# Kernel tuning notes

Hardware: AMD Instinct MI355X
Metric: run time of the kernel (lower is better)

The kernel has to match this reference:

```python
"""Interleaved hybrid backbone for a flow-matching generator over latent tokens.

Layer i uses token mixer (i mod 2): 0 -> multi-scale pooling mixer (PoolFormer style),
1 -> multi-head latent attention (DeepSeek-V3 style, low-rank q/kv, decoupled 2-D axial
rotary key). Every layer is followed by a dense SwiGLU FFN. Every sub-layer uses sandwich
RMSNorm with adaLN shift/scale/gate from SiLU(c) (latent) or SiLU(c_ctx) (context).
Context tokens are an un-noised prefix through the same weights: they read only context,
while latent tokens read context + latent.

Inputs:  x (BATCH, SEQ, D_MODEL), c (BATCH, D_MODEL), ctx (BATCH, CTX_LEN, D_MODEL),
         c_ctx (D_MODEL,), plus per-layer parameters.
Output:  latent stream (BATCH, SEQ, D_MODEL).
"""
import jax, jax.numpy as jnp
from jax import lax

D_MODEL = 2048
BATCH = 2
SEQ = 8192
DEPTH = 4

GRID_W = 64
CTX_LEN = 256
N_MIXERS = 2
N_POOL_LAYERS = (DEPTH + 1) // 2
N_MLA_LAYERS = DEPTH // 2
POOL_WINDOWS = (2, 4, 8, 16)
POOL_GROUPS = len(POOL_WINDOWS)
POOL_GW = D_MODEL // POOL_GROUPS
N_HEADS = 16
Q_LORA = 512
KV_LORA = 512
QK_NOPE = 128
ROPE_DIM = 64
AXIS_DIM = ROPE_DIM // 2
V_DIM = 128
QK_DIM = QK_NOPE + ROPE_DIM
ATTN_SCALE = QK_DIM ** -0.5
ROPE_BASE = 10000.0
Q_BLOCK = 128
D_FF = ((8 * D_MODEL // 3 + 255) // 256) * 256
RMS_EPS = 1e-6
N_MOD = 6


def rmsnorm(x, g):
    xf = x.astype(jnp.float32)
    xf = xf * lax.rsqrt(jnp.mean(xf * xf, axis=-1, keepdims=True) + RMS_EPS)
    return (xf * g.astype(jnp.float32)).astype(x.dtype)


def modulate(h, shift, scale):
    return h * (1.0 + scale) + shift


def swiglu(u, w1, w3, w2):
    return (jax.nn.silu(u @ w1) * (u @ w3)) @ w2


def axial_rope_tables(L):
    """cos/sin of shape (L, 2, AXIS_DIM//2): axis 0 = row angles, axis 1 = column angles."""
    rows = L // GRID_W
    row = jnp.repeat(jnp.arange(rows, dtype=jnp.float32), GRID_W)
    col = jnp.tile(jnp.arange(GRID_W, dtype=jnp.float32), rows)
    inv = ROPE_BASE ** (-jnp.arange(0, AXIS_DIM, 2, dtype=jnp.float32) / AXIS_DIM)
    ang = jnp.stack([row[:, None] * inv, col[:, None] * inv], axis=1)
    return jnp.cos(ang), jnp.sin(ang)


def apply_axial_rope(x, cos, sin):
    """x: (B, L, [H,] ROPE_DIM); first half of dims rotated by row, second by column."""
    extra = x.ndim - 3
    half = AXIS_DIM // 2
    xs = x.reshape(x.shape[:-1] + (2, 2, half))
    bshape = (cos.shape[0],) + (1,) * extra + (2, half)
    c = cos.reshape(bshape).astype(x.dtype)
    s = sin.reshape(bshape).astype(x.dtype)
    x1, x2 = xs[..., 0, :], xs[..., 1, :]
    out = jnp.stack([x1 * c - x2 * s, x2 * c + x1 * s], axis=-2)
    return out.reshape(x.shape)


def pool_mixer(u, w, scale):
    """Multi-scale centred mean pooling minus identity, per-group linear map, channel scale.
    u: (B, L, D); w: (G, GW, GW); scale: (D,)."""
    B, L, D = u.shape
    t = jnp.arange(L)
    uf = u.astype(jnp.float32)
    csum = jnp.concatenate([jnp.zeros((B, 1, D), jnp.float32), lax.cumsum(uf, axis=1)], axis=1)
    outs = []
    for g, win in enumerate(POOL_WINDOWS):
        lo = jnp.clip(t - win // 2, 0, L)
        hi = jnp.clip(t + win // 2, 0, L)
        cs_g = csum[..., g * POOL_GW:(g + 1) * POOL_GW]
        cnt = (hi - lo).astype(jnp.float32)[None, :, None]
        outs.append((cs_g[:, hi] - cs_g[:, lo]) / cnt - uf[..., g * POOL_GW:(g + 1) * POOL_GW])
    pooled = jnp.stack(outs, axis=2).astype(u.dtype)
    y = jnp.einsum('blgc,gcd->blgd', pooled, w).reshape(B, L, D)
    return y * scale


def mla_queries(u, w_dq, q_norm, w_uq):
    B, L, _ = u.shape
    q = (rmsnorm(u @ w_dq, q_norm) @ w_uq).reshape(B, L, N_HEADS, QK_DIM)
    return q[..., :QK_NOPE], q[..., QK_NOPE:]


def mla_keys_values(u, w_dkv, kv_norm, w_ukv):
    B, L, _ = u.shape
    ckv = u @ w_dkv
    c_kv, k_rope = ckv[..., :KV_LORA], ckv[..., KV_LORA:]
    kv = (rmsnorm(c_kv, kv_norm) @ w_ukv).reshape(B, L, N_HEADS, QK_NOPE + V_DIM)
    return kv[..., :QK_NOPE], k_rope, kv[..., QK_NOPE:]


def attend(q_nope, q_rope, k_nope, k_rope, v):
    """q_*: (B, Q, H, .); k_nope, v: (B, K, H, .); k_rope shared over heads: (B, K, ROPE_DIM)."""
    s = jnp.einsum('bqhd,bkhd->bhqk', q_nope, k_nope) + jnp.einsum('bqhr,bkr->bhqk', q_rope, k_rope)
    p = jax.nn.softmax(s.astype(jnp.float32) * ATTN_SCALE, axis=-1).astype(v.dtype)
    return jnp.einsum('bhqk,bkhd->bqhd', p, v)


def blocked_attention(q_nope, q_rope, k_nope, k_rope, v):
    """Dense bidirectional attention swept over 128-query blocks."""
    B, L = q_nope.shape[:2]
    nb = L // Q_BLOCK

    def blocks(a):
        return jnp.moveaxis(a.reshape((B, nb, Q_BLOCK) + a.shape[2:]), 1, 0)

    out = lax.map(lambda qs: attend(qs[0], qs[1], k_nope, k_rope, v), (blocks(q_nope), blocks(q_rope)))
    return jnp.moveaxis(out, 0, 1).reshape(B, L, N_HEADS * V_DIM)


def mla_mixer(u, uc, cos, sin, w_dqkv, q_norm, w_uq, kv_norm, w_ukv, w_o, ctx_out):
    w_dq, w_dkv = w_dqkv[:, :Q_LORA], w_dqkv[:, Q_LORA:]
    qn, qr = mla_queries(u, w_dq, q_norm, w_uq)
    kn, kr, v = mla_keys_values(u, w_dkv, kv_norm, w_ukv)
    qr = apply_axial_rope(qr, cos, sin)
    kr = apply_axial_rope(kr, cos, sin)
    kn_c, kr_c, v_c = mla_keys_values(uc, w_dkv, kv_norm, w_ukv)
    k_nope = jnp.concatenate([kn_c, kn], axis=1)
    k_rope = jnp.concatenate([kr_c, kr], axis=1)
    vv = jnp.concatenate([v_c, v], axis=1)
    y = blocked_attention(qn, qr, k_nope, k_rope, vv) @ w_o
    yc = None
    if ctx_out:
        B, C = uc.shape[:2]
        qn_c, qr_c = mla_queries(uc, w_dq, q_norm, w_uq)
        yc = attend(qn_c, qr_c, kn_c, kr_c, v_c).reshape(B, C, N_HEADS * V_DIM) @ w_o
    return y, yc


def setup_inputs(seed: int = 0) -> dict:
    key = jax.random.key(seed)
    ks = jax.random.split(key, 18)
    D = D_MODEL

    def nrm(k, shape, scale):
        return jax.random.normal(k, shape, jnp.float32) * scale

    return {
        "x": nrm(ks[0], (BATCH, SEQ, D), 1.0),
        "c": nrm(ks[1], (BATCH, D), 1.0),
        "ctx": nrm(ks[2], (BATCH, CTX_LEN, D), 1.0),
        "c_ctx": nrm(ks[3], (D,), 1.0),
        "ada_w": nrm(ks[4], (DEPTH, D, N_MOD * D), 0.5 * D ** -0.5),
        "ada_b": nrm(ks[5], (DEPTH, N_MOD * D), 0.01),
        "norm_g": 1.0 + nrm(ks[6], (DEPTH, 4, D), 0.05),
        "pool_w": nrm(ks[7], (N_POOL_LAYERS, POOL_GROUPS, POOL_GW, POOL_GW), POOL_GW ** -0.5),
        "pool_scale": 1.0 + nrm(ks[8], (N_POOL_LAYERS, D), 0.1),
        "mla_w_dqkv": nrm(ks[9], (N_MLA_LAYERS, D, Q_LORA + KV_LORA + ROPE_DIM), D ** -0.5),
        "mla_q_norm": 1.0 + nrm(ks[10], (N_MLA_LAYERS, Q_LORA), 0.05),
        "mla_w_uq": nrm(ks[11], (N_MLA_LAYERS, Q_LORA, N_HEADS * QK_DIM), Q_LORA ** -0.5),
        "mla_kv_norm": 1.0 + nrm(ks[12], (N_MLA_LAYERS, KV_LORA), 0.05),
        "mla_w_ukv": nrm(ks[13], (N_MLA_LAYERS, KV_LORA, N_HEADS * (QK_NOPE + V_DIM)), KV_LORA ** -0.5),
        "mla_w_o": nrm(ks[14], (N_MLA_LAYERS, N_HEADS * V_DIM, D), (N_HEADS * V_DIM) ** -0.5),
        "ffn_w1": nrm(ks[15], (DEPTH, D, D_FF), D ** -0.5),
        "ffn_w3": nrm(ks[16], (DEPTH, D, D_FF), D ** -0.5),
        "ffn_w2": nrm(ks[17], (DEPTH, D_FF, D), D_FF ** -0.5),
    }


def reference(x, c, ctx, c_ctx, ada_w, ada_b, norm_g, pool_w, pool_scale, mla_w_dqkv, mla_q_norm,
              mla_w_uq, mla_kv_norm, mla_w_ukv, mla_w_o, ffn_w1, ffn_w3, ffn_w2):
    L = x.shape[1]
    cos, sin = axial_rope_tables(L)
    s_lat = jax.nn.silu(c)[:, None, :]
    s_ctx = jax.nn.silu(c_ctx)[None, None, :]
    h, hc = x, ctx
    for i in range(DEPTH):
        ctx_out = i < DEPTH - 1
        use_pool = i % N_MIXERS == 0
        j = i // N_MIXERS
        mod = jnp.split(s_lat @ ada_w[i] + ada_b[i], N_MOD, axis=-1)
        mod_c = jnp.split(s_ctx @ ada_w[i] + ada_b[i], N_MOD, axis=-1)
        u = modulate(rmsnorm(h, norm_g[i, 0]), mod[0], mod[1])
        if use_pool:
            y = pool_mixer(u, pool_w[j], pool_scale[j])
            if ctx_out:
                uc = modulate(rmsnorm(hc, norm_g[i, 0]), mod_c[0], mod_c[1])
                yc = pool_mixer(uc, pool_w[j], pool_scale[j])
        else:
            uc = modulate(rmsnorm(hc, norm_g[i, 0]), mod_c[0], mod_c[1])
            y, yc = mla_mixer(u, uc, cos, sin, mla_w_dqkv[j], mla_q_norm[j], mla_w_uq[j],
                              mla_kv_norm[j], mla_w_ukv[j], mla_w_o[j], ctx_out)
        h = h + mod[2] * rmsnorm(y, norm_g[i, 1])
        u = modulate(rmsnorm(h, norm_g[i, 2]), mod[3], mod[4])
        h = h + mod[5] * rmsnorm(swiglu(u, ffn_w1[i], ffn_w3[i], ffn_w2[i]), norm_g[i, 3])
        if ctx_out:
            hc = hc + mod_c[2] * rmsnorm(yc, norm_g[i, 1])
            uc = modulate(rmsnorm(hc, norm_g[i, 2]), mod_c[3], mod_c[4])
            hc = hc + mod_c[5] * rmsnorm(swiglu(uc, ffn_w1[i], ffn_w3[i], ffn_w2[i]), norm_g[i, 3])
    return h
```

## Files before the change

### kernel.hip

```cpp
#include <hip/hip_runtime.h>
#include <cstdio>
#include <cstdint>

#ifndef MK_PER_PHASE
#define MK_PER_PHASE 0
#endif

#ifndef PROBE_DBL
#define PROBE_DBL 0
#endif
#define LAS __attribute__((address_space(3)))
#define GAS __attribute__((address_space(1)))
typedef unsigned short bf16_t;
typedef short bf16x8 __attribute__((ext_vector_type(8)));
typedef short s16x4 __attribute__((ext_vector_type(4)));
typedef float f32x4 __attribute__((ext_vector_type(4)));
typedef float f32x2 __attribute__((ext_vector_type(2)));
typedef float f32x16 __attribute__((ext_vector_type(16)));
typedef unsigned u32x4 __attribute__((ext_vector_type(4)));
typedef unsigned u32x2 __attribute__((ext_vector_type(2)));

constexpr int D = 2048, SEQ = 8192, NB = 2, CTXL = 256, TL = NB * SEQ, TC = NB * CTXL, T = TL + TC;
constexpr int DFF = 5632, NH = 16, QKD = 192, NOPE = 128, ROPED = 64, VD = 128, QL = 512, KVL = 512;
constexpr int NDQKV = 1280;
// ... 184 lines not shown
            for (int m = 0; m < 4; ++m) { const int row = row0 + ai * HALF + m * 16; float gv[8];
#pragma unroll
                for (int n = 0; n < 2; ++n)
#pragma unroll
                    for (int j = 0; j < 4; ++j) { const float a = acc[ai][0][m][n][j], b = acc[ai][1][m][n][j]; gv[n * 4 + j] = a * __builtin_amdgcn_rcpf(1.f + __expf(-a)) * b; }
                u32x4 w; w.x = cvt_pk_bf16(gv[0], gv[1]); w.y = cvt_pk_bf16(gv[2], gv[3]); w.z = cvt_pk_bf16(gv[4], gv[5]); w.w = cvt_pk_bf16(gv[6], gv[7]);
                *(u32x4*)(O + (size_t)row * ldc + col0) = w; }
    }
};
struct EpiUp {
    bf16_t* Q; bf16_t* KV; const float* ssq_q; const float* ssq_kv;
    __device__ __forceinline__ int a_off(int pn) const { return pn < NQ / BM ? 0 : QL; }
    __device__ __forceinline__ void operator()(const f32x4 (&acc)[2][2][4][2], const Unit& u, int wr, int wc, int fr, int fq) const {
        const bool isq = u.pn < NQ / BM; const int ldc = isq ? NQ : NKV; bf16_t* O = isq ? Q : KV; const float* ssq = isq ? ssq_q : ssq_kv;
        const int row0 = u.pm * BM + wr * 64 + fr, col0 = (isq ? u.pn : u.pn - NQ / BM) * BM + wc * 32 + 8 * fq;
#pragma unroll
        for (int ai = 0; ai < 2; ++ai)
#pragma unroll
            for (int m = 0; m < 4; ++m) { const int row = row0 + ai * HALF + m * 16; bf16_t* rowp = O + (size_t)row * ldc + col0;
                const f32x4 sa = *(const f32x4*)(ssq + (size_t)row * 8), sb = *(const f32x4*)(ssq + (size_t)row * 8 + 4);
                const float rs = __builtin_amdgcn_rsqf((((sa[0] + sa[1]) + (sa[2] + sa[3])) + ((sb[0] + sb[1]) + (sb[2] + sb[3]))) * (1.f / 512.f) + RMS_EPS);
#pragma unroll
                for (int bj = 0; bj < 2; ++bj) { const f32x4 v0 = acc[ai][bj][m][0] * rs, v1 = acc[ai][bj][m][1] * rs;
                    u32x4 w; w.x = cvt_pk_bf16(v0[0], v0[1]); w.y = cvt_pk_bf16(v0[2], v0[3]); w.z = cvt_pk_bf16(v1[0], v1[1]); w.w = cvt_pk_bf16(v1[2], v1[3]);
                    *(u32x4*)(rowp + bj * HALF) = w; } }
    }
};
}
namespace att {
constexpr int QBLK = 32, KVBLK = 64;
constexpr float SCALE = 0.07216878364870322f;
constexpr float THR = 8.f;
#ifndef ATT_SDEPTH
#define ATT_SDEPTH 1
#endif
constexpr int SDEPTH = ATT_SDEPTH;
constexpr int SHM_V = KVBLK * VD * 2, SHM_K = KVBLK * QKD * 2;
constexpr int LDS_BYTES = 2 * SHM_V + 2 * SHM_K + NWAVES * 64 * 4;
// ... 226 lines not shown
    float rli[16];
#pragma unroll
    for (int r = 0; r < 16; ++r) rli[r] = __builtin_amdgcn_rcpf(li_l[crow(r, hi)]);
    bf16_t* Ow = U.Ob + (size_t)(wid * QBLK) * D;
#pragma unroll
    for (int r = 0; r < 16; ++r) { const int orow = crow(r, hi);
#pragma unroll
        for (int d0 = 0; d0 < 4; ++d0) Ow[(size_t)orow * D + d0 * 32 + r32] = (bf16_t)(cvt_pk_bf16(o[d0][r] * rli[r], 0.f) & 0xffffu); }
    TILE_BAR();
#undef KROW
#undef DMA
#undef TILE_BAR
#undef RESC2
}

__device__ __forceinline__ void attn_unit3(const Unit& U, const bf16_t* __restrict__ KR, const float* __restrict__ ropetab, LAS unsigned char* lds) {
    int tid = threadIdx.x; asm volatile("" : "+v"(tid));
    const int wid = __builtin_amdgcn_readfirstlane(tid >> 6), lane = tid & 63, r32 = lane & 31, hi = lane >> 5, half = wid >> 2;
    LAS float* wsf = (LAS float*)(lds + 3 * SLOT) + wid * 64; LAS float* li_l = wsf; LAS float* al_l = wsf + 32;
    float m_reg = -1e30f, l_reg = 0; f32x16 o[4] = {}; bf16x8 qr[12];
    const bf16_t* Qw = U.Qb + (size_t)(wid * QBLK + r32) * NQ + hi * 8;
#pragma unroll
    for (int d0 = 0; d0 < 12; ++d0) qr[d0] = *reinterpret_cast<const bf16x8*>(Qw + d0 * 16);
    if (U.qpos0 >= 0) { const int t = U.qpos0 + wid * QBLK + r32, pr = t >> 6, pc = t & 63;
        rope8(qr[8], qr[9], ropetab + (pr * 16 + hi * 8) * 2); rope8(qr[10], qr[11], ropetab + (pc * 16 + hi * 8) * 2); }
    unsigned von[2], vov[2], vor;
#pragma unroll
    for (int i = 0; i < 2; ++i) { const int p = (wid * 2 + i) * 64 + lane;
        { const int row = p >> 4, c = (p & 15) ^ (row & 15); von[i] = (unsigned)(row * (NKV * 2) + c * 16); }
        { const int sub = p >> 5, within = p & 31, kk = (sub >> 2) * 8 + (within >> 2), k = (kk & ~0xC) | ((kk & 4) << 1) | ((kk & 8) >> 1), c = (sub & 3) * 32 + (within & 3) * 8; vov[i] = (unsigned)(k * (NKV * 2) + NOPE * 2 + c * 2); } }
// ... 113 lines not shown
    unsigned sum, cnt, mine, sp = 0u;
    for (;;) {
        sum = 0u; cnt = 0u; mine = 0u;
#pragma unroll
        for (unsigned j = 0; j < 16; ++j) { const unsigned c = xb_ld(&bar[XB_XCNT(j)]); sum += c; cnt += (c > 0u) ? 1u : 0u; mine = (j == x) ? c : mine; }
        if (sum == G) break;
        __builtin_amdgcn_s_sleep(1);
        if ((++sp & 255u) == 0u) { if (xb_ld(&bar[XB_TMO])) break; if (sp > XB_SPIN_CAP) { atomicAdd(&bar[XB_TMO], 1u); break; } }
    }
    nloc = mine > 0u ? mine : 1u; nx = cnt > 0u ? cnt : 1u;
}
__device__ __forceinline__ void xcd_barrier(const XcdBarrier& b) {
    asm volatile("s_waitcnt vmcnt(0)" ::: "memory");
    __syncthreads();
    if (threadIdx.x == 0) {
        unsigned* bar = b.bar;
        __builtin_amdgcn_s_waitcnt(0);
        unsigned nloc = b.st[0], nx = b.st[1];
        if (nloc == 0u) { xcd_barrier_complete(bar, b.x, nloc, nx); b.st[0] = nloc; b.st[1] = nx; }
        const unsigned old = xb_add(&bar[XB_XSUB(b.x)], 1u);
        const unsigned gen = old / nloc;
        if (old + 1u == (gen + 1u) * nloc) {
            __builtin_amdgcn_fence(__ATOMIC_RELEASE, "agent");
            asm volatile("s_waitcnt vmcnt(0)" ::: "memory");
            const unsigned og = xb_add(&bar[XB_TOP], 1u);
            const unsigned tg = og / nx;
            if (og + 1u == (tg + 1u) * nx) xb_add(&bar[XB_TOPGEN], 1u);
            else XB_SPIN(xb_ld(&bar[XB_TOPGEN]) == tg, bar);
            __builtin_amdgcn_fence(__ATOMIC_ACQUIRE, "agent");
            xb_add(&bar[XB_XGEN(b.x)], 1u);
            asm volatile("s_waitcnt vmcnt(0)" ::: "memory");
        } else {
            XB_SPIN(xb_ld(&bar[XB_XGEN(b.x)]) == gen, bar);
            __builtin_amdgcn_fence(__ATOMIC_ACQUIRE, "agent");
            asm volatile("s_waitcnt vmcnt(0)" ::: "memory");
        }
    }
    __syncthreads();
}

#define LDS_WAIT() asm volatile("s_waitcnt lgkmcnt(0)" ::: "memory")
__device__ __forceinline__ void tr_item(const float* __restrict__ W, int ldw, int k0, int n0, bf16_t* __restrict__ WT, int ldt, int drow0, const float* __restrict__ ksc, const float* __restrict__ nsc, LAS float* scr, int lane) {
    const float ns = nsc ? nsc[n0 + (lane & 31)] : 1.f;
    float v[32];
    const float* wp = W + (size_t)(k0 + (lane >> 5)) * ldw + n0 + (lane & 31);
#pragma unroll
    for (int i = 0; i < 32; ++i) v[i] = wp[(size_t)(2 * i) * ldw];
    if (ksc) {
#pragma unroll
        for (int i = 0; i < 32; ++i) v[i] *= ksc[k0 + 2 * i + (lane >> 5)]; }
#pragma unroll
    for (int i = 0; i < 32; ++i) scr[(2 * i + (lane >> 5)) * 33 + (lane & 31)] = v[i] * ns;
    LDS_WAIT(); asm volatile("" ::: "memory");
    const int c = lane & 7;
#pragma unroll
    for (int j = 0; j < 4; ++j) { const int n = (lane >> 3) + 8 * j; const LAS float* s = scr + (8 * c) * 33 + n;
        u32x4 o; o.x = cvt_pk_bf16(s[0 * 33], s[1 * 33]); o.y = cvt_pk_bf16(s[2 * 33], s[3 * 33]); o.z = cvt_pk_bf16(s[4 * 33], s[5 * 33]); o.w = cvt_pk_bf16(s[6 * 33], s[7 * 33]);
        *(u32x4*)(WT + (size_t)(drow0 + n) * ldt + k0 + 8 * c) = o; }
    LDS_WAIT(); asm volatile("" ::: "memory");
}

constexpr int I_F = (D / 64) * (DFF / 32);
// ... 18 lines not shown
    constexpr int I_UQ = (QL / 64) * (NQ / 32), I_UKV = (KVL / 64) * (NKV / 32);
    constexpr int I_O = (D / 64) * (D / 32);
    constexpr int N_FFN = 12 * I_F, N_POOL = 8 * I_P, N_DQ = 2 * I_DQ, N_UQ = 2 * I_UQ, N_UKV = 2 * I_UKV, N_O = 2 * I_O;
    constexpr int NITEMS = N_FFN + N_POOL + N_DQ + N_UQ + N_UKV + N_O;
    for (int it = gw; it < NITEMS; it += ngw) {
        int r = it;
        if (r < N_FFN) { ffn_item(I.w1, I.w3, I.w2, W13, W2, r / (3 * I_F), r % (3 * I_F), scr, lane); continue; }
        r -= N_FFN;
        if (r < N_POOL) { const int jg = r / I_P, item = r % I_P, j = jg >> 2, g = jg & 3, nblk = 512 / 32, kb = item / nblk, nb = item % nblk;
            tr_item(I.pool_w + (size_t)jg * 512 * 512, 512, kb * 64, nb * 32, WPOOL + (size_t)j * D * 512, 512, g * 512 + nb * 32, nullptr, I.pool_scale + j * D + g * 512, scr, lane); continue; }
        r -= N_POOL;
        if (r < N_DQ) { const int j = r / I_DQ, item = r % I_DQ, nblk = 1088 / 32, kb = item / nblk, nb = item % nblk;
            tr_item(I.w_dqkv + (size_t)j * D * 1088, 1088, kb * 64, nb * 32, WDQKV + (size_t)j * NDQKV * D, D, nb * 32, nullptr, nullptr, scr, lane); continue; }
        r -= N_DQ;
        if (r < N_UQ) { const int j = r / I_UQ, item = r % I_UQ, nblk = NQ / 32, kb = item / nblk, nb = item % nblk;
            tr_item(I.w_uq + (size_t)j * QL * NQ, NQ, kb * 64, nb * 32, WUP + (size_t)j * NUP * 512, 512, nb * 32, I.q_norm + j * QL, nullptr, scr, lane); continue; }
        r -= N_UQ;
        if (r < N_UKV) { const int j = r / I_UKV, item = r % I_UKV, nblk = NKV / 32, kb = item / nblk, nb = item % nblk;
            tr_item(I.w_ukv + (size_t)j * KVL * NKV, NKV, kb * 64, nb * 32, WUP + (size_t)j * NUP * 512, 512, NQ + nb * 32, I.kv_norm + j * KVL, nullptr, scr, lane); continue; }
        r -= N_UKV;
        { const int j = r / I_O, item = r % I_O, nblk = D / 32, kb = item / nblk, nb = item % nblk;
            tr_item(I.w_o + (size_t)j * D * D, D, kb * 64, nb * 32, WO + (size_t)j * D * D, D, nb * 32, nullptr, nullptr, scr, lane); }
    }
    { constexpr int PER = (NDQKV - 1088) * D / 8;
        for (int i = gtid; i < 2 * PER; i += ngt) { const int j = i / PER, q = i % PER; *(u32x4*)(WDQKV + (size_t)j * NDQKV * D + (size_t)1088 * D + (size_t)q * 8) = (u32x4){0u, 0u, 0u, 0u}; } }
    if (gtid < 128 * 16) { const int pos = gtid >> 4, f = gtid & 15; const float inv = powf(10000.f, -(float)(2 * f) / 32.f), ang = (float)pos * inv;
        float* tab = (float*)(ws + WS_ROPE); tab[gtid * 2] = cosf(ang); tab[gtid * 2 + 1] = sinf(ang); }
    { float* MODP = (float*)(ws + WS_G); constexpr int NSTRIP = NMOD / 256, KLEN = D / KSPL;
        for (int task = gw; task < 4 * NSTRIP * KSPL; task += ngw) { const int ks = task % KSPL, st = (task / KSPL) % NSTRIP, l = task / (KSPL * NSTRIP), k0 = ks * KLEN;
            float sv[3][2];
#pragma unroll
            for (int h = 0; h < 2; ++h) { const int k = k0 + h * 64 + lane; const float c0 = I.c[k], c1 = I.c[D + k], c2 = I.c_ctx[k];
                sv[0][h] = c0 / (1.f + __expf(-c0)); sv[1][h] = c1 / (1.f + __expf(-c1)); sv[2][h] = c2 / (1.f + __expf(-c2)); }
            const float* wp = I.ada_w + ((size_t)l * D + k0) * NMOD + st * 256 + lane * 4;
            f32x4 a0 = {0.f, 0.f, 0.f, 0.f}, a1 = a0, a2 = a0;
#pragma unroll
            for (int h = 0; h < 2; ++h)
#pragma unroll 8
                for (int kk = 0; kk < 64; ++kk) { const f32x4 w = *(const f32x4*)(wp + (size_t)(h * 64 + kk) * NMOD);
                    a0 += w * __shfl(sv[0][h], kk); a1 += w * __shfl(sv[1][h], kk); a2 += w * __shfl(sv[2][h], kk); }
            float* mp = MODP + (size_t)ks * 12 * NMOD + (size_t)l * 3 * NMOD + st * 256 + lane * 4;
            *(f32x4*)mp = a0; *(f32x4*)(mp + NMOD) = a1; *(f32x4*)(mp + 2 * NMOD) = a2;
        } }
}

struct RN { const float* xin_lat; const float* xin_ctx; const bf16_t* hin; const bf16_t* Y; const float* Yp; int nparts; const float* gate; const float* gY; bf16_t* hout; float* fout;
            const float* gN; const float* shift; const float* scale; bf16_t* U; int nrows; const float* modp; const float* bias; float* mod_out; };
template <bool HAS_Y, bool WRITE_U, bool HIN_F32, bool HOUT_F32, bool MODP_IN = false>
__device__ __forceinline__ void resid_norm(const RN& a, LAS unsigned char* lds, int gw, int ngw, int tid) {
    asm volatile("" : "+v"(tid)); const int lane = tid & 63;
    typedef const GAS char* gcp; typedef GAS char* gp;
    if (MODP_IN) {
        for (int i = (gw * 64 + lane); i < 12 * NMOD / 4; i += ngw * 64) { f32x4 acc = *(const GAS f32x4*)((gcp)a.bias + 16 * ((size_t)(i / (3 * NMOD / 4)) * (NMOD / 4) + i % (NMOD / 4)));
            for (int p = 0; p < KSPL; ++p) acc += *(const GAS f32x4*)((gcp)a.modp + ((size_t)p * 12 * NMOD + (size_t)i * 4) * 4);
// ... 109 lines not shown
#endif
#ifndef EN_S6
#define EN_S6 1
#endif
#ifndef EN_S7
#define EN_S7 1
#endif
struct Args { const float* in[18]; float* out; unsigned char* ws; int ph_lo, ph_hi; };
constexpr int N_PHASES = 34;
constexpr int SPLIT_POOL = 2, SPLIT_WO = 8, SPLIT_FFN2 = 11;

__global__ void __launch_bounds__(NTHREADS, 2) mk_fwd(Args args) {
    extern __shared__ __attribute__((aligned(16))) unsigned char lds_raw[];
    LAS unsigned char* lds = (LAS unsigned char*)lds_raw;
    volatile LAS unsigned* MISC = (volatile LAS unsigned*)(lds + MISC_OFF);
    const int G = gridDim.x, bid = blockIdx.x, ngw = G * NWAVES, ngt = G * NTHREADS;
    unsigned char* ws = args.ws;
    for (int u = threadIdx.x; u < (LDS_BYTES - MISC_OFF) / 4; u += NTHREADS) ((LAS unsigned*)(lds + MISC_OFF))[u] = 0u;
    __syncthreads();
    const int lo = args.ph_lo, hi = args.ph_hi;
    const bool use_bar = (hi - lo) > 1;
    XcdBarrier bar; bar.bar = (unsigned*)(ws + WS_CTL) + CW_BAR; bar.x = 0; bar.st = MISC + 8;
    if (use_bar) bar = xcd_barrier_post((unsigned*)(ws + WS_CTL) + CW_BAR, MISC + 8);
#define IN(k) (lo <= (k) && (k) < hi)
#if PROBE_DBL == 9
#define PHASE_END(k) do { if (hi > (k) + 1) { xcd_barrier(bar); xcd_barrier(bar); } } while (0)
#else
#define PHASE_END(k) do { if (hi > (k) + 1) xcd_barrier(bar); } while (0)
#endif
#define SITE() int tid = threadIdx.x; asm volatile("" : "+v"(tid)); const int lane = tid & 63, wave = __builtin_amdgcn_readfirstlane(tid >> 6), gw = bid * NWAVES + wave, gtid = bid * NTHREADS + tid; \
               (void)lane; (void)gw; (void)gtid; const __attribute__((address_space(4))) char* kp_ = (const __attribute__((address_space(4))) char*)__builtin_amdgcn_kernarg_segment_ptr(); asm volatile("" : "+s"(kp_)); \
               unsigned char* wsl = *(unsigned char* const __attribute__((address_space(4)))*)(kp_ + 19 * 8); asm volatile("" : "+s"(wsl))
#define KIN(k) (*(const float* const __attribute__((address_space(4)))*)(kp_ + (k) * 8))
#define KOUT() (*(float* const __attribute__((address_space(4)))*)(kp_ + 18 * 8))
#define WP(type, off) ((type*)(wsl + (off)))

    if (EN_P0 && IN(0)) { SITE();
        In I; I.x = KIN(0); I.c = KIN(1); I.ctx = KIN(2); I.c_ctx = KIN(3); I.ada_w = KIN(4); I.ada_b = KIN(5); I.norm_g = KIN(6); I.pool_w = KIN(7);
        I.pool_scale = KIN(8); I.w_dqkv = KIN(9); I.q_norm = KIN(10); I.w_uq = KIN(11); I.kv_norm = KIN(12); I.w_ukv = KIN(13); I.w_o = KIN(14); I.w1 = KIN(15); I.w3 = KIN(16); I.w2 = KIN(17);
        prologue(I, wsl, lds, gw, ngw, wave, lane, gtid, ngt); PHASE_END(0); }
    if (EN_P1 && IN(1)) { SITE();
        RN a; a.xin_lat = KIN(0); a.xin_ctx = KIN(2); a.hin = nullptr; a.Y = nullptr; a.Yp = nullptr; a.nparts = 0; a.gate = nullptr; a.gY = nullptr; a.hout = nullptr; a.fout = nullptr;
        a.gN = KIN(6); a.shift = nullptr; a.scale = nullptr; a.U = WP(bf16_t, WS_U); a.nrows = T; a.modp = WP(const float, WS_G); a.bias = KIN(5); a.mod_out = WP(float, WS_MOD);
        resid_norm<false, true, true, false, true>(a, lds, gw, ngw, tid); PHASE_END(1); }

    for (int L = 0; L < 4; ++L) {
// ... 17 lines not shown
            pg8::EpiUp E{WP(bf16_t, WS_Q), WP(bf16_t, WS_KV), SSQ, SSQ + (size_t)8 * T};
            pg8::gemm_phase<pg8::EpiUp, pg8::StaticOrder>(lds, g, S, E);
#if PROBE_DBL == 3
            __syncthreads(); pg8::gemm_phase<pg8::EpiUp, pg8::StaticOrder>(lds, g, S, E);
#endif
            PHASE_END(base + 1); }
        if (EN_S2 && !pool && IN(base + 2)) { SITE();
            const bf16_t* Qb = WP(const bf16_t, WS_Q); const bf16_t* KV = WP(const bf16_t, WS_KV); bf16_t* P = WP(bf16_t, WS_P);
            const int nlat = NB * NH * (SEQ / 256), nunits = nlat + (L == 1 ? NB * NH : 0);
            for (int u = bid; u < nunits; u += G) {
                att::Unit A;
                if (u < nlat) { const int pair = (u >> 8) * 8 + (u & 7), qb = (u & 255) >> 3, b = pair >> 4, h = pair & 15; const int row0 = b * SEQ + qb * 256;
                    A.Qb = Qb + (size_t)row0 * NQ + h * QKD; A.KVh = KV + h * 256; A.Ob = P + (size_t)row0 * D + h * VD; A.kb_lat = b * SEQ; A.nt_lat = SEQ / 64; A.kb_ctx = TL + b * CTXL; A.NT = SEQ / 64 + CTXL / 64; A.qpos0 = qb * 256; }
                else { const int v = u - nlat, b = v >> 4, h = v & 15; const int row0 = TL + b * CTXL;
                    A.Qb = Qb + (size_t)row0 * NQ + h * QKD; A.KVh = KV + h * 256; A.Ob = P + (size_t)row0 * D + h * VD; A.kb_lat = 0; A.nt_lat = 0; A.kb_ctx = row0; A.NT = CTXL / 64; A.qpos0 = -1; }
                att::attn_unit2(A, WP(const bf16_t, WS_KR), WP(const float, WS_ROPE), lds);
            }
            PHASE_END(base + 2); }
        if (EN_S3 && IN(base + 3)) { SITE();
            pg8::Gemm g; pg8::EpiY E{WP(bf16_t, WS_Y), WP(float, WS_YP), D, TL, TC, 0, 0}; pg8::HybridOrder S;
            if (pool) { g = pg8::Gemm{WP(const bf16_t, WS_P), WP(const bf16_t, WS_WPOOL) + (size_t)j * D * 512, Mrows, D, 512, D, 512}; E.a_grp_tiles = 2; E.a_grp_off = 512; S.init(TL, Mrows, D, 512, G, bid, SPLIT_POOL); }
            else { g = pg8::Gemm{WP(const bf16_t, WS_P), WP(const bf16_t, WS_WO) + (size_t)j * D * D, Mrows, D, D, D, D}; S.init(TL, Mrows, D, D, G, bid, SPLIT_WO); }
            pg8::gemm_phase<pg8::EpiY, pg8::HybridOrder>(lds, g, S, E);
#if PROBE_DBL == 7
            __syncthreads(); pg8::gemm_phase<pg8::EpiY, pg8::HybridOrder>(lds, g, S, E);
#endif
            PHASE_END(base + 3); }
        if (EN_S4 && IN(base + 4)) { SITE(); const float* modL = WP(const float, WS_MOD) + (size_t)L * 3 * NMOD; const float* gL = KIN(6) + (size_t)L * 4 * D;
            RN a; a.xin_lat = KIN(0); a.xin_ctx = KIN(2); a.hin = WP(const bf16_t, WS_H); a.Y = WP(const bf16_t, WS_Y); a.Yp = WP(const float, WS_YP); a.nparts = Mrows > TL ? (pool ? SPLIT_POOL : SPLIT_WO) : 0; a.gate = modL + 2 * D; a.gY = gL + D;
            a.hout = WP(bf16_t, WS_H); a.fout = nullptr; a.gN = gL + 2 * D; a.shift = modL + 3 * D; a.scale = modL + 4 * D; a.U = WP(bf16_t, WS_U); a.nrows = Mrows; a.modp = nullptr; a.bias = nullptr; a.mod_out = nullptr;
            if (L == 0) resid_norm<true, true, true, false>(a, lds, gw, ngw, tid); else resid_norm<true, true, false, false>(a, lds, gw, ngw, tid);
// ... 51 lines not shown
```

Measured before the change: 8.439 ms.

## Fold softmax scale into Q weights and use exp2 attention with MFMA-initialised max

Adds a new attention unit (attn_unit5) that runs softmax in base-2 and folds the attention scale and log2(e) into the transposed W_uq weights at setup. The running max is subtracted by seeding the QK^T MFMA accumulator with -m, and the rescale test uses a log2-scaled threshold. Alongside this, the EpiUp epilogue hoists its RMS-scale loads out of the store loop, weight-transpose and modulation loads become nontemporal, the barrier reads the XCC id directly, and grid values are pinned to scalar registers. Goals are fewer VALU ops in the softmax, less epilogue latency and less cache pollution, at the cost of a slightly different numeric path. An unused register-staged variant (attn_unit4) is also added.

```diff
diff --git a/kernel.hip b/kernel.hip
--- a/kernel.hip
+++ b/kernel.hip
@@ -222,14 +222,19 @@
     __device__ __forceinline__ void operator()(const f32x4 (&acc)[2][2][4][2], const Unit& u, int wr, int wc, int fr, int fq) const {
         const bool isq = u.pn < NQ / BM; const int ldc = isq ? NQ : NKV; bf16_t* O = isq ? Q : KV; const float* ssq = isq ? ssq_q : ssq_kv;
         const int row0 = u.pm * BM + wr * 64 + fr, col0 = (isq ? u.pn : u.pn - NQ / BM) * BM + wc * 32 + 8 * fq;
+        float rs[2][4];
 #pragma unroll
         for (int ai = 0; ai < 2; ++ai)
 #pragma unroll
+            for (int m = 0; m < 4; ++m) { const int row = row0 + ai * HALF + m * 16;
+                const f32x4 sa = *(const f32x4*)(ssq + (size_t)row * 8), sb = *(const f32x4*)(ssq + (size_t)row * 8 + 4);
+                rs[ai][m] = __builtin_amdgcn_rsqf((((sa[0] + sa[1]) + (sa[2] + sa[3])) + ((sb[0] + sb[1]) + (sb[2] + sb[3]))) * (1.f / 512.f) + RMS_EPS); }
+#pragma unroll
+        for (int ai = 0; ai < 2; ++ai)
+#pragma unroll
             for (int m = 0; m < 4; ++m) { const int row = row0 + ai * HALF + m * 16; bf16_t* rowp = O + (size_t)row * ldc + col0;
-                const f32x4 sa = *(const f32x4*)(ssq + (size_t)row * 8), sb = *(const f32x4*)(ssq + (size_t)row * 8 + 4);
-                const float rs = __builtin_amdgcn_rsqf((((sa[0] + sa[1]) + (sa[2] + sa[3])) + ((sb[0] + sb[1]) + (sb[2] + sb[3]))) * (1.f / 512.f) + RMS_EPS);
-#pragma unroll
-                for (int bj = 0; bj < 2; ++bj) { const f32x4 v0 = acc[ai][bj][m][0] * rs, v1 = acc[ai][bj][m][1] * rs;
+#pragma unroll
+                for (int bj = 0; bj < 2; ++bj) { const f32x4 v0 = acc[ai][bj][m][0] * rs[ai][m], v1 = acc[ai][bj][m][1] * rs[ai][m];
                     u32x4 w; w.x = cvt_pk_bf16(v0[0], v0[1]); w.y = cvt_pk_bf16(v0[2], v0[3]); w.z = cvt_pk_bf16(v1[0], v1[1]); w.w = cvt_pk_bf16(v1[2], v1[3]);
                     *(u32x4*)(rowp + bj * HALF) = w; } }
     }
@@ -486,6 +491,175 @@
 #undef RESC2
 }
 
+constexpr float THRL = THR * 1.4426950408889634f;
+__device__ __forceinline__ void qkt2n(f32x16& p0, f32x16& p1, LAS const char* lds, int kn, int kr, const bf16x8* qr, const f32x16& negm) {
+#pragma unroll
+    for (int d0 = 0; d0 < 8; ++d0) { const int a = kn ^ (d0 << 5);
+        const bf16x8 b0 = *reinterpret_cast<LAS const bf16x8*>(lds + a), b1 = *reinterpret_cast<LAS const bf16x8*>(lds + a + 32 * 256);
+        if (d0 == 0) { p0 = __builtin_amdgcn_mfma_f32_32x32x16_bf16(b0, qr[0], negm, 0, 0, 0); p1 = __builtin_amdgcn_mfma_f32_32x32x16_bf16(b1, qr[0], negm, 0, 0, 0); }
+        else { p0 = __builtin_amdgcn_mfma_f32_32x32x16_bf16(b0, qr[d0], p0, 0, 0, 0); p1 = __builtin_amdgcn_mfma_f32_32x32x16_bf16(b1, qr[d0], p1, 0, 0, 0); } }
+#pragma unroll
+    for (int d0 = 0; d0 < 4; ++d0) { const int a = kr ^ (d0 << 5);
+        const bf16x8 b0 = *reinterpret_cast<LAS const bf16x8*>(lds + a), b1 = *reinterpret_cast<LAS const bf16x8*>(lds + a + 32 * 128);
+        p0 = __builtin_amdgcn_mfma_f32_32x32x16_bf16(b0, qr[8 + d0], p0, 0, 0, 0); p1 = __builtin_amdgcn_mfma_f32_32x32x16_bf16(b1, qr[8 + d0], p1, 0, 0, 0); }
+}
+template <bool FIRST>
+__device__ __forceinline__ void partialSM2(f32x16& p0, f32x16& p1, float& m_reg, f32x16& negm, float& alpha) {
+    float pmax = p0[0];
+#pragma unroll
+    for (int r = 1; r < 16; ++r) pmax = fmaxf(pmax, p0[r]);
+#pragma unroll
+    for (int r = 0; r < 16; ++r) pmax = fmaxf(pmax, p1[r]);
+    { auto rr = __builtin_amdgcn_permlane32_swap(__float_as_uint(pmax), __float_as_uint(pmax), false, false);
+      pmax = fmaxf(__uint_as_float(rr[0]), __uint_as_float(rr[1])); }
+    alpha = 1.f;
+    if (FIRST || !__builtin_expect(__all(pmax <= THRL), 1)) {
+        const float delta = FIRST ? pmax : fmaxf(pmax, 0.f);
+        if (!FIRST) alpha = __builtin_amdgcn_exp2f(-delta);
+        m_reg += delta;
+#pragma unroll
+        for (int r = 0; r < 16; ++r) { p0[r] -= delta; p1[r] -= delta; negm[r] = -m_reg; }
+    }
+#pragma unroll
+    for (int r = 0; r < 16; ++r) p0[r] = __builtin_amdgcn_exp2f(p0[r]);
+}
+__device__ __forceinline__ void attn_unit5(const Unit& U, const bf16_t* __restrict__ KR, const float* __restrict__ ropetab, LAS unsigned char* lds) {
+    int tid = threadIdx.x; asm volatile("" : "+v"(tid));
+    const int wid = __builtin_amdgcn_readfirstlane(tid >> 6), lane = tid & 63, r32 = lane & 31, hi = lane >> 5;
+    LAS float* wsf = (LAS float*)(lds + 3 * SLOT) + wid * 64; LAS float* li_l = wsf; LAS float* al_l = wsf + 32;
+    float m_reg = 0.f, l_reg = 0; f32x16 o[4] = {}; bf16x8 qr[12]; f32x16 negm = {};
+    const bf16_t* Qw = U.Qb + (size_t)(wid * QBLK + r32) * NQ + hi * 8;
+#pragma unroll
+    for (int d0 = 0; d0 < 12; ++d0) qr[d0] = *reinterpret_cast<const bf16x8*>(Qw + d0 * 16);
+    if (U.qpos0 >= 0) { const int t = U.qpos0 + wid * QBLK + r32, pr = t >> 6, pc = t & 63;
+        rope8(qr[8], qr[9], ropetab + (pr * 16 + hi * 8) * 2); rope8(qr[10], qr[11], ropetab + (pc * 16 + hi * 8) * 2); }
+    unsigned von[2], vov[2], vor;
+#pragma unroll
+    for (int i = 0; i < 2; ++i) { const int p = (wid * 2 + i) * 64 + lane;
+        { const int row = p >> 4, c = (p & 15) ^ (row & 15); von[i] = (unsigned)(row * (NKV * 2) + c * 16); }
+        { const int sub = p >> 5, within = p & 31, kk = (sub >> 2) * 8 + (within >> 2), k = (kk & ~0xC) | ((kk & 4) << 1) | ((kk & 8) >> 1), c = (sub & 3) * 32 + (within & 3) * 8; vov[i] = (unsigned)(k * (NKV * 2) + NOPE * 2 + c * 2); } }
+    { const int p = wid * 64 + lane, row = p >> 3, c = (p & 7) ^ ((row >> 1) & 7); vor = (unsigned)(row * (ROPED * 2) + c * 16); }
+    const int kn0 = r32 * 256 + ((hi ^ (r32 & 15)) << 4), kr0 = KR_OFF + r32 * 128 + ((hi ^ ((r32 >> 1) & 7)) << 4), vb0 = (int)(uintptr_t)lds + V_OFF + v_rd_base(lane);
+    const int nt_lat = U.nt_lat, kb_lat = U.kb_lat, kb_ctx = U.kb_ctx - 64 * nt_lat, NT = U.NT;
+    const bf16_t* KVh = U.KVh;
+    const unsigned ldsw2 = (unsigned)wid * 2048u, ldsw1 = (unsigned)wid * 1024u;
+#define KROW(j) (((j) < nt_lat ? kb_lat : kb_ctx) + 64 * (j))
+#define DMA(j, so) do { const size_t _k = (size_t)KROW(j); const char* _kv = (const char*)KVh + _k * (NKV * 2); const char* _kr = (const char*)KR + _k * (ROPED * 2); \
+    __builtin_amdgcn_global_load_lds((const unsigned*)(_kv + von[0]), (LAS unsigned*)(lds + (so) + ldsw2), 16, 0, 0); \
+    __builtin_amdgcn_global_load_lds((const unsigned*)(_kv + von[1]), (LAS unsigned*)(lds + (so) + ldsw2 + 1024), 16, 0, 0); \
+    __builtin_amdgcn_global_load_lds((const unsigned*)(_kr + vor), (LAS unsigned*)(lds + (so) + KR_OFF + ldsw1), 16, 0, 0); \
+    __builtin_amdgcn_global_load_lds((const unsigned*)(_kv + vov[0]), (LAS unsigned*)(lds + (so) + V_OFF + ldsw2), 16, 0, 0); \
+    __builtin_amdgcn_global_load_lds((const unsigned*)(_kv + vov[1]), (LAS unsigned*)(lds + (so) + V_OFF + ldsw2 + 1024), 16, 0, 0); } while (0)
+#define TILE_BAR() asm volatile("s_waitcnt vmcnt(0) lgkmcnt(0)\n\ts_barrier" ::: "memory")
+#define RESC2(a) do { if (__any((a) < 1.f)) { if (hi == 0) al_l[r32] = (a); asm volatile("s_waitcnt lgkmcnt(0)" ::: "memory"); \
+    _Pragma("unroll") for (int d = 0; d < 4; ++d) _Pragma("unroll") for (int r = 0; r < 16; ++r) o[d][r] *= al_l[crow(r, hi)]; } } while (0)
+    f32x16 pA0, pA1, pB0, pB1; float alA, alB; bf16x8 pa0, pa1, pa2, pa3;
+    int s_prev = 0, s_cur = SLOT, s_next = 2 * SLOT;
+    DMA(0, 0); DMA(1, SLOT); TILE_BAR();
+    qkt2n(pA0, pA1, (LAS const char*)lds, kn0, kr0, qr, negm); partialSM2<true>(pA0, pA1, m_reg, negm, alA);
+    for (int j = 1; j + 1 < NT; j += 2) {
+        DMA(j + 1, s_next); SBAR();
+        qkt2n(pB0, pB1, (LAS const char*)lds, kn0 + s_cur, kr0 + s_cur, qr, negm);
+        finishSM(pA0, pA1, alA, l_reg, pa0, pa1, pa2, pa3); SBAR();
+        pv_d0(o, vb0 + s_prev, pa0, pa1, pa2, pa3); partialSM2<false>(pB0, pB1, m_reg, negm, alB);
+        RESC2(alB); TILE_BAR();
+        { const int t = s_prev; s_prev = s_cur; s_cur = s_next; s_next = t; }
+        if (j + 2 < NT) DMA(j + 2, s_next); SBAR();
+        qkt2n(pA0, pA1, (LAS const char*)lds, kn0 + s_cur, kr0 + s_cur, qr, negm);
+        finishSM(pB0, pB1, alB, l_reg, pa0, pa1, pa2, pa3); SBAR();
+        pv_d0(o, vb0 + s_prev, pa0, pa1, pa2, pa3); partialSM2<false>(pA0, pA1, m_reg, negm, alA);
+        RESC2(alA); TILE_BAR();
+        { const int t = s_prev; s_prev = s_cur; s_cur = s_next; s_next = t; }
+    }
+    SBAR(); qkt2n(pB0, pB1, (LAS const char*)lds, kn0 + s_cur, kr0 + s_cur, qr, negm);
+    finishSM(pA0, pA1, alA, l_reg, pa0, pa1, pa2, pa3); SBAR();
+    pv_d0(o, vb0 + s_prev, pa0, pa1, pa2, pa3); partialSM2<false>(pB0, pB1, m_reg, negm, alB);
+    RESC2(alB);
+    finishSM(pB0, pB1, alB, l_reg, pa0, pa1, pa2, pa3); SBAR();
+    pv_d0(o, vb0 + s_cur, pa0, pa1, pa2, pa3);
+    if (hi == 0) li_l[r32] = l_reg; asm volatile("s_waitcnt lgkmcnt(0)" ::: "memory");
+    float rli[16];
+#pragma unroll
+    for (int r = 0; r < 16; ++r) rli[r] = __builtin_amdgcn_rcpf(li_l[crow(r, hi)]);
+    bf16_t* Ow = U.Ob + (size_t)(wid * QBLK) * D;
+#pragma unroll
+    for (int r = 0; r < 16; ++r) { const int orow = crow(r, hi);
+#pragma unroll
+        for (int d0 = 0; d0 < 4; ++d0) Ow[(size_t)orow * D + d0 * 32 + r32] = (bf16_t)(cvt_pk_bf16(o[d0][r] * rli[r], 0.f) & 0xffffu); }
+    TILE_BAR();
+#undef KROW
+#undef DMA
+#undef TILE_BAR
+#undef RESC2
+}
+
+__device__ __forceinline__ void attn_unit4(const Unit& U, const bf16_t* __restrict__ KR, const float* __restrict__ ropetab, LAS unsigned char* lds) {
+    int tid = threadIdx.x; asm volatile("" : "+v"(tid));
+    const int wid = __builtin_amdgcn_readfirstlane(tid >> 6), lane = tid & 63, r32 = lane & 31, hi = lane >> 5;
+    LAS float* wsf = (LAS float*)(lds + 3 * SLOT) + wid * 64; LAS float* li_l = wsf; LAS float* al_l = wsf + 32;
+    float m_reg = -1e30f, l_reg = 0; f32x16 o[4] = {}; bf16x8 qr[12];
+    const bf16_t* Qw = U.Qb + (size_t)(wid * QBLK + r32) * NQ + hi * 8;
+#pragma unroll
+    for (int d0 = 0; d0 < 12; ++d0) qr[d0] = *reinterpret_cast<const bf16x8*>(Qw + d0 * 16);
+    if (U.qpos0 >= 0) { const int t = U.qpos0 + wid * QBLK + r32, pr = t >> 6, pc = t & 63;
+        rope8(qr[8], qr[9], ropetab + (pr * 16 + hi * 8) * 2); rope8(qr[10], qr[11], ropetab + (pc * 16 + hi * 8) * 2); }
+    const int sr = tid >> 4, sc = (tid & 15) * 8, rr = tid >> 3;
+    const unsigned vo0 = (unsigned)(sr * NKV + sc) * 2u, vo1 = (unsigned)((32 + sr) * NKV + sc) * 2u, vo2 = (unsigned)(rr * ROPED + (tid & 7) * 8) * 2u;
+    const int wn0 = sr * 256 + (((tid & 15) ^ (sr & 15)) << 4), wn1 = wn0 + 32 * 256, wr0 = KR_OFF + rr * 128 + (((tid & 7) ^ ((rr >> 1) & 7)) << 4), wv0 = V_OFF + v_st(sr, sc), wv1 = V_OFF + v_st(32 + sr, sc);
+    bf16x8 sv0, sv1, sk0, sk1, sk2;
+    const int kn0 = r32 * 256 + ((hi ^ (r32 & 15)) << 4), kr0 = KR_OFF + r32 * 128 + ((hi ^ ((r32 >> 1) & 7)) << 4), vb0 = (int)(uintptr_t)lds + V_OFF + v_rd_base(lane);
+    const int nt_lat = U.nt_lat, kb_lat = U.kb_lat, kb_ctx = U.kb_ctx - 64 * nt_lat, NT = U.NT;
+    const bf16_t* KVh = U.KVh;
+    const unsigned ldsw2 = (unsigned)wid * 2048u, ldsw1 = (unsigned)wid * 1024u;
+#define KROW(j) (((j) < nt_lat ? kb_lat : kb_ctx) + 64 * (j))
+#define SLOAD(j) do { const size_t _k = (size_t)KROW(j); const char* _kv = (const char*)KVh + _k * (NKV * 2); const char* _kr = (const char*)KR + _k * (ROPED * 2); \
+    sv0 = *reinterpret_cast<const bf16x8*>(_kv + vo0 + NOPE * 2); sv1 = *reinterpret_cast<const bf16x8*>(_kv + vo1 + NOPE * 2); \
+    sk0 = *reinterpret_cast<const bf16x8*>(_kv + vo0); sk1 = *reinterpret_cast<const bf16x8*>(_kv + vo1); sk2 = *reinterpret_cast<const bf16x8*>(_kr + vo2); } while (0)
+#define SWRITE(so) do { *(LAS bf16x8*)(lds + (so) + wv0) = sv0; *(LAS bf16x8*)(lds + (so) + wv1) = sv1; *(LAS bf16x8*)(lds + (so) + wn0) = sk0; *(LAS bf16x8*)(lds + (so) + wn1) = sk1; *(LAS bf16x8*)(lds + (so) + wr0) = sk2; } while (0)
+#define TILE_BAR() asm volatile("s_waitcnt lgkmcnt(0)\n\ts_barrier" ::: "memory")
+#define RESC2(a) do { if (__any((a) < 1.f)) { if (hi == 0) al_l[r32] = (a); asm volatile("s_waitcnt lgkmcnt(0)" ::: "memory"); \
+    _Pragma("unroll") for (int d = 0; d < 4; ++d) _Pragma("unroll") for (int r = 0; r < 16; ++r) o[d][r] *= al_l[crow(r, hi)]; } } while (0)
+    f32x16 pA0, pA1, pB0, pB1; float mnA, mnB, alA, alB; bf16x8 pa0, pa1, pa2, pa3;
+    int s_prev = 0, s_cur = SLOT, s_next = 2 * SLOT;
+    SLOAD(0); SWRITE(0); SLOAD(1); SWRITE(SLOT); TILE_BAR();
+    qkt2(pA0, pA1, (LAS const char*)lds, kn0, kr0, qr); partialSM(pA0, pA1, m_reg, mnA, alA);
+    for (int j = 1; j + 1 < NT; j += 2) {
+        SLOAD(j + 1); SBAR();
+        qkt2(pB0, pB1, (LAS const char*)lds, kn0 + s_cur, kr0 + s_cur, qr);
+        finishSM(pA0, pA1, alA, l_reg, pa0, pa1, pa2, pa3); SBAR();
+        pv_d0(o, vb0 + s_prev, pa0, pa1, pa2, pa3); partialSM(pB0, pB1, m_reg, mnB, alB);
+        RESC2(alB); SWRITE(s_next); TILE_BAR();
+        { const int t = s_prev; s_prev = s_cur; s_cur = s_next; s_next = t; }
+        if (j + 2 < NT) SLOAD(j + 2); SBAR();
+        qkt2(pA0, pA1, (LAS const char*)lds, kn0 + s_cur, kr0 + s_cur, qr);
+        finishSM(pB0, pB1, alB, l_reg, pa0, pa1, pa2, pa3); SBAR();
+        pv_d0(o, vb0 + s_prev, pa0, pa1, pa2, pa3); partialSM(pA0, pA1, m_reg, mnA, alA);
+        RESC2(alA); if (j + 2 < NT) SWRITE(s_next); TILE_BAR();
+        { const int t = s_prev; s_prev = s_cur; s_cur = s_next; s_next = t; }
+    }
+    SBAR(); qkt2(pB0, pB1, (LAS const char*)lds, kn0 + s_cur, kr0 + s_cur, qr);
+    finishSM(pA0, pA1, alA, l_reg, pa0, pa1, pa2, pa3); SBAR();
+    pv_d0(o, vb0 + s_prev, pa0, pa1, pa2, pa3); partialSM(pB0, pB1, m_reg, mnB, alB);
+    RESC2(alB);
+    finishSM(pB0, pB1, alB, l_reg, pa0, pa1, pa2, pa3); SBAR();
+    pv_d0(o, vb0 + s_cur, pa0, pa1, pa2, pa3);
+    if (hi == 0) li_l[r32] = l_reg; asm volatile("s_waitcnt lgkmcnt(0)" ::: "memory");
+    float rli[16];
+#pragma unroll
+    for (int r = 0; r < 16; ++r) rli[r] = __builtin_amdgcn_rcpf(li_l[crow(r, hi)]);
+    bf16_t* Ow = U.Ob + (size_t)(wid * QBLK) * D;
+#pragma unroll
+    for (int r = 0; r < 16; ++r) { const int orow = crow(r, hi);
+#pragma unroll
+        for (int d0 = 0; d0 < 4; ++d0) Ow[(size_t)orow * D + d0 * 32 + r32] = (bf16_t)(cvt_pk_bf16(o[d0][r] * rli[r], 0.f) & 0xffffu); }
+    TILE_BAR();
+#undef KROW
+#undef SLOAD
+#undef SWRITE
+#undef TILE_BAR
+#undef RESC2
+}
+
 __device__ __forceinline__ void attn_unit3(const Unit& U, const bf16_t* __restrict__ KR, const float* __restrict__ ropetab, LAS unsigned char* lds) {
     int tid = threadIdx.x; asm volatile("" : "+v"(tid));
     const int wid = __builtin_amdgcn_readfirstlane(tid >> 6), lane = tid & 63, r32 = lane & 31, hi = lane >> 5, half = wid >> 2;
@@ -629,11 +803,12 @@
     asm volatile("s_waitcnt vmcnt(0)" ::: "memory");
     __syncthreads();
     if (threadIdx.x == 0) {
-        unsigned* bar = b.bar;
+        unsigned* bar = b.bar; asm volatile("" : "+s"(bar));
         __builtin_amdgcn_s_waitcnt(0);
+        const unsigned bx = xb_xcc_id();
         unsigned nloc = b.st[0], nx = b.st[1];
-        if (nloc == 0u) { xcd_barrier_complete(bar, b.x, nloc, nx); b.st[0] = nloc; b.st[1] = nx; }
-        const unsigned old = xb_add(&bar[XB_XSUB(b.x)], 1u);
+        if (nloc == 0u) { xcd_barrier_complete(bar, bx, nloc, nx); b.st[0] = nloc; b.st[1] = nx; }
+        const unsigned old = xb_add(&bar[XB_XSUB(bx)], 1u);
         const unsigned gen = old / nloc;
         if (old + 1u == (gen + 1u) * nloc) {
             __builtin_amdgcn_fence(__ATOMIC_RELEASE, "agent");
@@ -643,10 +818,10 @@
             if (og + 1u == (tg + 1u) * nx) xb_add(&bar[XB_TOPGEN], 1u);
             else XB_SPIN(xb_ld(&bar[XB_TOPGEN]) == tg, bar);
             __builtin_amdgcn_fence(__ATOMIC_ACQUIRE, "agent");
-            xb_add(&bar[XB_XGEN(b.x)], 1u);
+            xb_add(&bar[XB_XGEN(bx)], 1u);
             asm volatile("s_waitcnt vmcnt(0)" ::: "memory");
         } else {
-            XB_SPIN(xb_ld(&bar[XB_XGEN(b.x)]) == gen, bar);
+            XB_SPIN(xb_ld(&bar[XB_XGEN(bx)]) == gen, bar);
             __builtin_amdgcn_fence(__ATOMIC_ACQUIRE, "agent");
             asm volatile("s_waitcnt vmcnt(0)" ::: "memory");
         }
@@ -655,12 +830,12 @@
 }
 
 #define LDS_WAIT() asm volatile("s_waitcnt lgkmcnt(0)" ::: "memory")
-__device__ __forceinline__ void tr_item(const float* __restrict__ W, int ldw, int k0, int n0, bf16_t* __restrict__ WT, int ldt, int drow0, const float* __restrict__ ksc, const float* __restrict__ nsc, LAS float* scr, int lane) {
-    const float ns = nsc ? nsc[n0 + (lane & 31)] : 1.f;
+__device__ __forceinline__ void tr_item(const float* __restrict__ W, int ldw, int k0, int n0, bf16_t* __restrict__ WT, int ldt, int drow0, const float* __restrict__ ksc, const float* __restrict__ nsc, LAS float* scr, int lane, float mul = 1.f) {
+    const float ns = (nsc ? nsc[n0 + (lane & 31)] : 1.f) * mul;
     float v[32];
     const float* wp = W + (size_t)(k0 + (lane >> 5)) * ldw + n0 + (lane & 31);
 #pragma unroll
-    for (int i = 0; i < 32; ++i) v[i] = wp[(size_t)(2 * i) * ldw];
+    for (int i = 0; i < 32; ++i) v[i] = __builtin_nontemporal_load(wp + (size_t)(2 * i) * ldw);
     if (ksc) {
 #pragma unroll
         for (int i = 0; i < 32; ++i) v[i] *= ksc[k0 + 2 * i + (lane >> 5)]; }
@@ -709,7 +884,7 @@
             tr_item(I.w_dqkv + (size_t)j * D * 1088, 1088, kb * 64, nb * 32, WDQKV + (size_t)j * NDQKV * D, D, nb * 32, nullptr, nullptr, scr, lane); continue; }
         r -= N_DQ;
         if (r < N_UQ) { const int j = r / I_UQ, item = r % I_UQ, nblk = NQ / 32, kb = item / nblk, nb = item % nblk;
-            tr_item(I.w_uq + (size_t)j * QL * NQ, NQ, kb * 64, nb * 32, WUP + (size_t)j * NUP * 512, 512, nb * 32, I.q_norm + j * QL, nullptr, scr, lane); continue; }
+            tr_item(I.w_uq + (size_t)j * QL * NQ, NQ, kb * 64, nb * 32, WUP + (size_t)j * NUP * 512, 512, nb * 32, I.q_norm + j * QL, nullptr, scr, lane, att::SCALE * 1.4426950408889634f); continue; }
         r -= N_UQ;
         if (r < N_UKV) { const int j = r / I_UKV, item = r % I_UKV, nblk = NKV / 32, kb = item / nblk, nb = item % nblk;
             tr_item(I.w_ukv + (size_t)j * KVL * NKV, NKV, kb * 64, nb * 32, WUP + (size_t)j * NUP * 512, 512, NQ + nb * 32, I.kv_norm + j * KVL, nullptr, scr, lane); continue; }
@@ -732,7 +907,7 @@
 #pragma unroll
             for (int h = 0; h < 2; ++h)
 #pragma unroll 8
-                for (int kk = 0; kk < 64; ++kk) { const f32x4 w = *(const f32x4*)(wp + (size_t)(h * 64 + kk) * NMOD);
+                for (int kk = 0; kk < 64; ++kk) { const f32x4 w = __builtin_nontemporal_load((const f32x4*)(wp + (size_t)(h * 64 + kk) * NMOD));
                     a0 += w * __shfl(sv[0][h], kk); a1 += w * __shfl(sv[1][h], kk); a2 += w * __shfl(sv[2][h], kk); }
             float* mp = MODP + (size_t)ks * 12 * NMOD + (size_t)l * 3 * NMOD + st * 256 + lane * 4;
             *(f32x4*)mp = a0; *(f32x4*)(mp + NMOD) = a1; *(f32x4*)(mp + 2 * NMOD) = a2;
@@ -872,11 +1047,15 @@
     extern __shared__ __attribute__((aligned(16))) unsigned char lds_raw[];
     LAS unsigned char* lds = (LAS unsigned char*)lds_raw;
     volatile LAS unsigned* MISC = (volatile LAS unsigned*)(lds + MISC_OFF);
-    const int G = gridDim.x, bid = blockIdx.x, ngw = G * NWAVES, ngt = G * NTHREADS;
+    const int G0 = gridDim.x, bid0 = blockIdx.x;
     unsigned char* ws = args.ws;
     for (int u = threadIdx.x; u < (LDS_BYTES - MISC_OFF) / 4; u += NTHREADS) ((LAS unsigned*)(lds + MISC_OFF))[u] = 0u;
     __syncthreads();
+#if MK_PER_PHASE
     const int lo = args.ph_lo, hi = args.ph_hi;
+#else
+    constexpr int lo = 0, hi = N_PHASES;
+#endif
     const bool use_bar = (hi - lo) > 1;
     XcdBarrier bar; bar.bar = (unsigned*)(ws + WS_CTL) + CW_BAR; bar.x = 0; bar.st = MISC + 8;
     if (use_bar) bar = xcd_barrier_post((unsigned*)(ws + WS_CTL) + CW_BAR, MISC + 8);
@@ -886,8 +1065,8 @@
 #else
 #define PHASE_END(k) do { if (hi > (k) + 1) xcd_barrier(bar); } while (0)
 #endif
-#define SITE() int tid = threadIdx.x; asm volatile("" : "+v"(tid)); const int lane = tid & 63, wave = __builtin_amdgcn_readfirstlane(tid >> 6), gw = bid * NWAVES + wave, gtid = bid * NTHREADS + tid; \
-               (void)lane; (void)gw; (void)gtid; const __attribute__((address_space(4))) char* kp_ = (const __attribute__((address_space(4))) char*)__builtin_amdgcn_kernarg_segment_ptr(); asm volatile("" : "+s"(kp_)); \
+#define SITE() int tid = threadIdx.x, G = G0, bid = bid0; asm volatile("" : "+v"(tid), "+s"(G), "+s"(bid)); const int lane = tid & 63, wave = __builtin_amdgcn_readfirstlane(tid >> 6), gw = bid * NWAVES + wave, gtid = bid * NTHREADS + tid, ngw = G * NWAVES, ngt = G * NTHREADS; \
+               (void)lane; (void)gw; (void)gtid; (void)ngw; (void)ngt; const __attribute__((address_space(4))) char* kp_ = (const __attribute__((address_space(4))) char*)__builtin_amdgcn_kernarg_segment_ptr(); asm volatile("" : "+s"(kp_)); \
                unsigned char* wsl = *(unsigned char* const __attribute__((address_space(4)))*)(kp_ + 19 * 8); asm volatile("" : "+s"(wsl))
 #define KIN(k) (*(const float* const __attribute__((address_space(4)))*)(kp_ + (k) * 8))
 #define KOUT() (*(float* const __attribute__((address_space(4)))*)(kp_ + 18 * 8))
@@ -935,7 +1114,7 @@
                     A.Qb = Qb + (size_t)row0 * NQ + h * QKD; A.KVh = KV + h * 256; A.Ob = P + (size_t)row0 * D + h * VD; A.kb_lat = b * SEQ; A.nt_lat = SEQ / 64; A.kb_ctx = TL + b * CTXL; A.NT = SEQ / 64 + CTXL / 64; A.qpos0 = qb * 256; }
                 else { const int v = u - nlat, b = v >> 4, h = v & 15; const int row0 = TL + b * CTXL;
                     A.Qb = Qb + (size_t)row0 * NQ + h * QKD; A.KVh = KV + h * 256; A.Ob = P + (size_t)row0 * D + h * VD; A.kb_lat = 0; A.nt_lat = 0; A.kb_ctx = row0; A.NT = CTXL / 64; A.qpos0 = -1; }
-                att::attn_unit2(A, WP(const bf16_t, WS_KR), WP(const float, WS_ROPE), lds);
+                att::attn_unit5(A, WP(const bf16_t, WS_KR), WP(const float, WS_ROPE), lds);
             }
             PHASE_END(base + 2); }
         if (EN_S3 && IN(base + 3)) { SITE();
```

New measurement: 8.260 ms. -2.1%, faster.
